# Kernel optimization log

Hardware: AMD Instinct MI355X
Metric: run time of the kernel (lower is better)

## Reference

```python
import numpy as np
import jax
import jax.numpy as jnp
from jax import lax

D_MODEL = 1024
BATCH = 8
SEQ = 8192
DEPTH = 2
DEC_BATCH = 8
DEC_SEQ = 32
PAST_LEN = 4096

CHUNK = 64
Q_BLOCK = 128
N_EVEN = (DEPTH + 1) // 2
N_ODD = DEPTH // 2
RET_H = 4
RET_D = 128
RET_W = RET_H * RET_D
ROPE_BASE = 10000.0
FOX_H = 8
FOX_D = 64
FOX_W = FOX_H * FOX_D
AB_IN = 4 * RET_W + 3 * FOX_W + FOX_H
AB_OUT = RET_W + FOX_W
S5_GROUP = 16
S5_G = D_MODEL // S5_GROUP
S5_P = 64
DT_MIN = 1e-3
DT_MAX = 1e-1
MEM_LEN = 256
X_H = 4
X_D = D_MODEL // X_H
D_FF = 4 * D_MODEL
EPS = 1e-6
NEG_INF = -1e30
F32 = jnp.float32


def _rmsnorm(x, w):
    xf = x.astype(F32)
    y = xf * lax.rsqrt(jnp.mean(xf * xf, axis=-1, keepdims=True) + EPS)
    return y * w.astype(F32)


def _rotary(x, pos):
    half = x.shape[-1] // 2
    inv = ROPE_BASE ** (-jnp.arange(half, dtype=F32) / half)
    ang = pos.astype(F32)[:, None] * inv[None, :]
    cos = jnp.cos(ang)[None, :, None, :]
    sin = jnp.sin(ang)[None, :, None, :]
    xf = x.astype(F32)
    x1, x2 = xf[..., :half], xf[..., half:]
    return jnp.concatenate([x1 * cos - x2 * sin, x2 * cos + x1 * sin], axis=-1)


def _head_groupnorm(o, w):
    mu = jnp.mean(o, axis=-1, keepdims=True)
    var = jnp.mean(jnp.square(o - mu), axis=-1, keepdims=True)
    return (o - mu) * lax.rsqrt(var + EPS) * w.astype(F32)


def _retention(q, k, v, s0, chunk):
    B, T, H, d = q.shape
    n = T // chunk
    qc = q.reshape(B, n, chunk, H, d)
    kc = k.reshape(B, n, chunk, H, d)
    vc = v.reshape(B, n, chunk, H, d)
    lg = jnp.log(1.0 - 2.0 ** (-5.0 - jnp.arange(H, dtype=F32)))
    idx = jnp.arange(chunk, dtype=F32)
    dec_in = jnp.exp(lg[:, None, None] * jnp.abs(idx[:, None] - idx[None, :]))
    w_q = jnp.exp(lg[None, :] * (idx[:, None] + 1.0))
    w_k = jnp.exp(lg[None, :] * (chunk - 1.0 - idx[:, None]))
    scores = jnp.einsum('bnihd,bnjhd->bnhij', qc, kc) * dec_in
    intra = jnp.einsum('bnhij,bnjhe->bnihe', scores, vc)
    kv = jnp.einsum('bnjhd,bnjhe->nbhde', kc * w_k[:, :, None], vc)
    decay_chunk = jnp.exp(lg * chunk)[None, :, None, None]

    def step(s, kv_c):
        return s * decay_chunk + kv_c, s

    s_fin, s_before = lax.scan(step, s0, kv)
    inter = jnp.einsum('bnihd,nbhde->bnihe', qc * w_q[:, :, None], s_before)
    return (intra + inter).reshape(B, T, H, d), s_fin


def _fox_attend(q, k, v, cq, ck, qpos, kpos):
    s = jnp.einsum('bqhd,bkhd->bhqk', q, k).astype(F32) * (FOX_D ** -0.5)
    s = s + jnp.swapaxes(cq, 1, 2)[..., :, None] - jnp.swapaxes(ck, 1, 2)[..., None, :]
    s = jnp.where(kpos[None, :] <= qpos[:, None], s, NEG_INF)
    p = jax.nn.softmax(s, axis=-1)
    return jnp.einsum('bhqk,bkhd->bqhd', p.astype(v.dtype), v)


def _fox_prompt(q, k, v, logf):
    B, T, H, Dh = q.shape
    c = jnp.cumsum(logf, axis=1)
    kpos = jnp.arange(T)

    def block(i):
        start = i * Q_BLOCK
        qb = lax.dynamic_slice_in_dim(q, start, Q_BLOCK, axis=1)
        cb = lax.dynamic_slice_in_dim(c, start, Q_BLOCK, axis=1)
        return _fox_attend(qb, k, v, cb, c, start + jnp.arange(Q_BLOCK), kpos)

    out = lax.map(block, jnp.arange(T // Q_BLOCK))
    return jnp.moveaxis(out, 0, 1).reshape(B, T, H, Dh)


def _fox_sample(q, k, v, logf, k_past, v_past, logf_past):
    L = q.shape[1]
    P = k_past.shape[1]
    k_all = jnp.concatenate([k_past.astype(k.dtype), k], axis=1)
    v_all = jnp.concatenate([v_past.astype(v.dtype), v], axis=1)
    c = jnp.cumsum(jnp.concatenate([logf_past.astype(F32), logf], axis=1), axis=1)
    return _fox_attend(q, k_all, v_all, c[:, P:], c, P + jnp.arange(L), jnp.arange(P + L))


def _ab_mixer(h, pos, p, e, st):
    B, T, _ = h.shape
    z = h @ p['w_in_ab'][e]
    splits = [RET_W, 2 * RET_W, 3 * RET_W, 4 * RET_W,
              4 * RET_W + FOX_W, 4 * RET_W + 2 * FOX_W, 4 * RET_W + 3 * FOX_W]
    rq, rk, rv, rg, fq, fk, fv, fl = jnp.split(z, splits, axis=-1)
    rq = _rotary(rq.reshape(B, T, RET_H, RET_D), pos)
    rk = _rotary(rk.reshape(B, T, RET_H, RET_D), pos) * (RET_D ** -0.5)
    rv = rv.reshape(B, T, RET_H, RET_D).astype(F32)
    if st is None:
        s0 = jnp.zeros((B, RET_H, RET_D, RET_D), F32)
        blk = CHUNK
    else:
        s0 = st['ret'][e].astype(F32)
        blk = T
    ro, s_new = _retention(rq, rk, rv, s0, blk)
    ro = _head_groupnorm(ro, p['ret_gn_w'][e]).reshape(B, T, RET_W) * jax.nn.silu(rg.astype(F32))
    fq = fq.reshape(B, T, FOX_H, FOX_D)
    fk = fk.reshape(B, T, FOX_H, FOX_D)
    fv = fv.reshape(B, T, FOX_H, FOX_D)
    logf = jax.nn.log_sigmoid(fl.astype(F32) + p['b_fox_f'][e].astype(F32))
    if st is None:
        fo = _fox_prompt(fq, fk, fv, logf)
    else:
        fo = _fox_sample(fq, fk, fv, logf, st['fox_k'][e], st['fox_v'][e], st['fox_logf'][e])
    mixed = jnp.concatenate([ro.astype(h.dtype), fo.reshape(B, T, FOX_W).astype(h.dtype)], axis=-1)
    return mixed @ p['w_out_ab'][e], (s_new, fk, fv, logf)


def _s5_discretize(lam_re, lam_im, log_dt, b_re, b_im):
    lam_re = lam_re.astype(F32)
    lam_im = lam_im.astype(F32)
    dt = jnp.exp(log_dt.astype(F32))[:, None]
    mag = jnp.exp(lam_re * dt)
    a_re = mag * jnp.cos(lam_im * dt)
    a_im = mag * jnp.sin(lam_im * dt)
    den = lam_re * lam_re + lam_im * lam_im
    num_re = a_re - 1.0
    f_re = (num_re * lam_re + a_im * lam_im) / den
    f_im = (a_im * lam_re - num_re * lam_im) / den
    b_re = b_re.astype(F32)
    b_im = b_im.astype(F32)
    bb_re = f_re[..., None] * b_re - f_im[..., None] * b_im
    bb_im = f_re[..., None] * b_im + f_im[..., None] * b_re
    return a_re, a_im, bb_re, bb_im


def _s5_combine(e1, e2):
    a1r, a1i, b1r, b1i = e1
    a2r, a2i, b2r, b2i = e2
    return (a2r * a1r - a2i * a1i, a2r * a1i + a2i * a1r,
            a2r * b1r - a2i * b1i + b2r, a2r * b1i + a2i * b1r + b2i)


def _s5_mixer(h, p, o, st):
    B, T, _ = h.shape
    u = (h @ p['w_in_c'][o]).astype(F32).reshape(B, T, S5_G, S5_GROUP)
    a_re, a_im, bb_re, bb_im = _s5_discretize(p['s5_lambda_re'][o], p['s5_lambda_im'][o],
                                              p['s5_log_dt'][o], p['s5_b_re'][o], p['s5_b_im'][o])
    bu_re = jnp.einsum('gpc,btgc->btgp', bb_re, u)
    bu_im = jnp.einsum('gpc,btgc->btgp', bb_im, u)
    if st is not None:
        x0_re = st['s5_re'][o].astype(F32)
        x0_im = st['s5_im'][o].astype(F32)
        bu_re = bu_re.at[:, 0].add(a_re * x0_re - a_im * x0_im)
        bu_im = bu_im.at[:, 0].add(a_re * x0_im + a_im * x0_re)
    A_re = jnp.broadcast_to(a_re, bu_re.shape)
    A_im = jnp.broadcast_to(a_im, bu_im.shape)
    _, _, xr, xi = lax.associative_scan(_s5_combine, (A_re, A_im, bu_re, bu_im), axis=1)
    c_re = p['s5_c_re'][o].astype(F32)
    c_im = p['s5_c_im'][o].astype(F32)
    y = (jnp.einsum('gcp,btgp->btgc', c_re, xr) - jnp.einsum('gcp,btgp->btgc', c_im, xi)
         + p['s5_d'][o].astype(F32) * u)
    y = y.reshape(B, T, D_MODEL).astype(h.dtype)
    g = y @ p['w_glu'][o]
    out = g[..., :D_MODEL] * jax.nn.sigmoid(g[..., D_MODEL:])
    return out, (xr[:, -1], xi[:, -1])


def _memory_kv(mem, norm_w, w_k, w_v):
    B, M, _ = mem.shape
    m = _rmsnorm(mem, norm_w).astype(mem.dtype)
    return (m @ w_k).reshape(B, M, X_H, X_D), (m @ w_v).reshape(B, M, X_H, X_D)


def _cross_attn(h, mk, mv, w_q, w_o):
    B, T, _ = h.shape
    q = (h @ w_q).reshape(B, T, X_H, X_D)
    s = jnp.einsum('bthd,bmhd->bhtm', q, mk.astype(q.dtype)).astype(F32) * (X_D ** -0.5)
    pr = jax.nn.softmax(s, axis=-1)
    o = jnp.einsum('bhtm,bmhd->bthd', pr.astype(h.dtype), mv.astype(h.dtype))
    return o.reshape(B, T, D_MODEL) @ w_o


def _sq_relu_mlp(h, w_up, w_down):
    return jnp.square(jax.nn.relu(h @ w_up)) @ w_down


def _run_group(x, pos, p, mem=None, st=None):
    dt = x.dtype
    new = {'ret': [], 'fox_k': [], 'fox_v': [], 'fox_logf': [], 's5_re': [], 's5_im': [],
           'mem_k': [], 'mem_v': []}
    for layer in range(DEPTH):
        g = p['norm_w'][layer]
        h = _rmsnorm(x, g[0]).astype(dt)
        if layer % 2 == 0:
            mix, (s_ret, fk, fv, flf) = _ab_mixer(h, pos, p, layer // 2, st)
            new['ret'].append(s_ret)
            new['fox_k'].append(fk)
            new['fox_v'].append(fv)
            new['fox_logf'].append(flf)
        else:
            mix, (sr, si) = _s5_mixer(h, p, layer // 2, st)
            new['s5_re'].append(sr)
            new['s5_im'].append(si)
        x = x + _rmsnorm(mix, g[1]).astype(dt)
        h = _rmsnorm(x, g[2]).astype(dt)
        if st is None:
            mk, mv = _memory_kv(mem, p['mem_norm_w'][layer], p['w_xk'][layer], p['w_xv'][layer])
            new['mem_k'].append(mk)
            new['mem_v'].append(mv)
        else:
            mk, mv = st['mem_k'][layer], st['mem_v'][layer]
        x = x + _rmsnorm(_cross_attn(h, mk, mv, p['w_xq'][layer], p['w_xo'][layer]), g[3]).astype(dt)
        h = _rmsnorm(x, g[4]).astype(dt)
        x = x + _rmsnorm(_sq_relu_mlp(h, p['w_up'][layer], p['w_down'][layer]), g[5]).astype(dt)
    return x, new


def setup_inputs(seed: int = 0) -> dict:
    key = jax.random.key(seed)
    ks = jax.random.split(key, 40)
# ... rest of the reference not shown
```

## Files before the change

kernel.hip:

```cpp
#include <hip/hip_runtime.h>
#include <hip/hip_cooperative_groups.h>
#include <cstdio>
#include <cstdint>
namespace cg = cooperative_groups;
namespace pg8 {
#define PG8_LAS __attribute__((address_space(3)))
typedef unsigned short bf16_t;
typedef short bf16x8 __attribute__((ext_vector_type(8)));
typedef float f32x4 __attribute__((ext_vector_type(4)));
typedef unsigned u32x4 __attribute__((ext_vector_type(4)));
constexpr int BM = 256, BK = 64, HALF = 128, HTB = HALF * BK * 2  , STAGE_BYTES = 8 * HTB, NXCD = 8, WGM = 8;

__host__ __device__ __forceinline__ int lds_byte(int r, int c) { const int st = (r >> 4) * 2 + (c >> 5), rr = r & 15, cc = c & 31, ob = rr * 64 + cc * 2; return st * 1024 + (ob ^ (((ob >> 9) & 1) << 5)); }
__host__ __device__ __forceinline__ void stage_rc(int b, int& R, int& C) { const int st = b / 1024, sb = b % 1024, swz = sb ^ (((sb >> 9) & 1) << 5); R = (st >> 1) * 16 + swz / 64; C = (st & 1) * 32 + (swz % 64) / 2; }
__host__ __device__ __forceinline__ int perm32(int rho) { const int n = rho >> 4, i = rho & 15; return 8 * (i >> 2) + 4 * n + (i & 3); }

struct Unit { int pm, pn; };
struct Gemm { const bf16_t* A; const bf16_t* Bt; int M, N, K; };

struct StaticOrder {
    int nM, nN, nwg, G, c;
    __host__ __device__ void init(int M, int N, int G_, int c_) { nM = M / BM; nN = N / BM; nwg = nM * nN; G = G_; c = c_; }
    __host__ __device__ bool next(int i, Unit& u) const {
        const long L = (long)i * G + c; if (L >= nwg) return false;
// ... 450 lines not shown
    }
    if (OUT == 0) { const float rx = rsqrtf(wave_sum(s2) * (1.f / 1024.f) + EPS); if (lane == 0) rs[row] = rx; }
}
template <int IN, int OUT> __device__ __forceinline__ void resnorm_phase(const bf16_t* mix, const float* xp, const float* xs, bf16_t* xb, const float* ga, float* rs, float* yout, int gw, int ngw, int lane) {
    int row = gw * 2;
    if (row >= R) return;
    RnRow a0, a1, b0, b1;
    rn_load<IN>(a0, mix, xp, xs, xb, row, lane); rn_load<IN>(a1, mix, xp, xs, xb, row + 1, lane);
    for (;;) {
        const int nrow = row + ngw * 2;
        const bool more = nrow < R;
        if (more) { rn_load<IN>(b0, mix, xp, xs, xb, nrow, lane); rn_load<IN>(b1, mix, xp, xs, xb, nrow + 1, lane); }
        rn_proc<OUT>(a0, ga, xb, rs, yout, row, lane); rn_proc<OUT>(a1, ga, xb, rs, yout, row + 1, lane);
        if (!more) break;
        a0 = b0; a1 = b1; row = nrow;
    }
}

__device__ __forceinline__ float ret_lg2(int h) { return __log2f(1.f - ex2((float)(-5 - h))); }
__device__ __forceinline__ void ret_passA(const Params& P, int wid, int lane) {
    bf16_t* B = (bf16_t*)(P.ws + WS_B);
    bf16_t* KV = (bf16_t*)(P.ws + WS_C);
    bf16_t* KVS = (bf16_t*)(P.ws + WS_KVS);
    const int l32 = lane & 31, hh = lane >> 5;
    const int mt = wid >> 1, nt0 = (wid & 1) * 2;
    for (int u = blockIdx.x; u < 4096 + 32; u += gridDim.x) {
        const bool samp = u >= 4096;
        f32x16 d0 = {}, d1 = {};
        if (!samp) {
            const bf16_t* vt = B + B_VT + (size_t)u * 8192; const bf16_t* kt = B + B_KT + (size_t)u * 8192;
#pragma unroll
            for (int ks = 0; ks < 4; ++ks) {
                const bf16x8 a = *(const bf16x8*)(vt + (32 * mt + l32) * 64 + 16 * ks + 8 * hh);
                const bf16x8 b0 = *(const bf16x8*)(kt + (32 * nt0 + l32) * 64 + 16 * ks + 8 * hh);
                const bf16x8 b1 = *(const bf16x8*)(kt + (32 * nt0 + 32 + l32) * 64 + 16 * ks + 8 * hh);
                d0 = MFMA32(a, b0, d0); d1 = MFMA32(a, b1, d1);
            }
            bf16_t* o = KV + (size_t)u * 16384;
#pragma unroll
            for (int r = 0; r < 16; ++r) { const int e = 32 * mt + (r & 3) + 8 * (r >> 2) + 4 * hh; o[e * 128 + 32 * nt0 + l32] = f2bf(d0[r]); o[e * 128 + 32 * nt0 + 32 + l32] = f2bf(d1[r]); }
        } else {
            const int bh = u - 4096, hd = bh & 3;
            const bf16_t* vt = B + B_VTS + (size_t)bh * 4096; const bf16_t* kt = B + B_KTS + (size_t)bh * 4096;
#pragma unroll
            for (int ks = 0; ks < 2; ++ks) {
                const bf16x8 a = *(const bf16x8*)(vt + (32 * mt + l32) * 32 + 16 * ks + 8 * hh);
                const bf16x8 b0 = *(const bf16x8*)(kt + (32 * nt0 + l32) * 32 + 16 * ks + 8 * hh);
                const bf16x8 b1 = *(const bf16x8*)(kt + (32 * nt0 + 32 + l32) * 32 + 16 * ks + 8 * hh);
                d0 = MFMA32(a, b0, d0); d1 = MFMA32(a, b1, d1);
            }
            const float g32 = ex2(ret_lg2(hd) * 32.f);
            const float* s0 = P.in[2] + (size_t)bh * 16384; float* so = P.out + O_RSS + (size_t)bh * 16384; bf16_t* sb = KVS + (size_t)bh * 16384;
#pragma unroll
            for (int r = 0; r < 16; ++r) {
                const int e = 32 * mt + (r & 3) + 8 * (r >> 2) + 4 * hh;
#pragma unroll
                for (int q = 0; q < 2; ++q) {
                    const int dp = 32 * nt0 + 32 * q + l32, d = (dp >> 1) + 64 * (dp & 1);
                    const float s = s0[d * 128 + e];
                    so[d * 128 + e] = s * g32 + (q ? d1[r] : d0[r]);
                    sb[e * 128 + dp] = f2bf(s);
                }
            }
        }
    }
}
__device__ __forceinline__ void ret_passB(const Params& P, int tid) {
    unsigned* KV = (unsigned*)(P.ws + WS_C);
    for (int i = blockIdx.x * 512 + tid; i < 32 * 8192; i += gridDim.x * 512) {
        const int bh = i >> 13, idx = i & 8191;
        const float dec = ex2(ret_lg2(bh & 3) * 64.f);
        unsigned* p = KV + (size_t)bh * 128 * 8192 + idx;
        float s0 = 0.f, s1 = 0.f;
        for (int n0 = 0; n0 < 128; n0 += 16) {
            unsigned v[16];
#pragma unroll
            for (int k = 0; k < 16; ++k) v[k] = p[(size_t)(n0 + k) * 8192];
#pragma unroll
            for (int k = 0; k < 16; ++k) { p[(size_t)(n0 + k) * 8192] = pk2(s0, s1); s0 = s0 * dec + bflo(v[k]); s1 = s1 * dec + bfhi(v[k]); }
        }
        const int e = idx >> 6, dp = (idx & 63) * 2;
        float* so = P.out + O_RSP + (size_t)bh * 16384;
        so[(dp >> 1) * 128 + e] = s0;
        so[((dp >> 1) + 64) * 128 + e] = s1;
    }
}
template <int L> __device__ __forceinline__ void ret_unitC(const Params& P, LAS float* red, int bh, int n, int wid, int lane) {
    const bf16_t* B = (const bf16_t*)(P.ws + WS_B);
    const int l32 = lane & 31, hh = lane >> 5, hd = bh & 3, b = bh >> 2;
    const int et = wid >> 1, it = wid & 1;
    const bool act = (L == 64) || (it == 0);
    const int row0 = (L == 64) ? (b * T + n * 64) : (RP + b * 32);
    const bf16_t* sbef = (L == 64) ? (const bf16_t*)(P.ws + WS_C) + (size_t)(bh * 128 + n) * 16384 : (const bf16_t*)(P.ws + WS_KVS) + (size_t)bh * 16384;
    const bf16_t* vt = (L == 64) ? B + B_VT + (size_t)(bh * 128 + n) * 8192 : B + B_VTS + (size_t)bh * 4096;
    const float lg2 = ret_lg2(hd);
    const int i = 32 * it + l32;
    f32x16 acc = {};
    float s1 = 0.f, s2 = 0.f;
    if (act) {
        bf16x8 qf[8];
#pragma unroll
        for (int ks = 0; ks < 8; ++ks) qf[ks] = *(const bf16x8*)(B + B_RQ + (size_t)(row0 + i) * 512 + hd * 128 + 16 * ks + 8 * hh);
#pragma unroll
        for (int ks = 0; ks < 8; ++ks) { const bf16x8 a = *(const bf16x8*)(sbef + (32 * et + l32) * 128 + 16 * ks + 8 * hh); acc = MFMA32(a, qf[ks], acc); }
        acc = acc * ex2(lg2 * (float)(i + 1));
#pragma unroll
        for (int jt = 0; jt < L / 32; ++jt) {
            f32x16 sc = {};
#pragma unroll
            for (int ks = 0; ks < 8; ++ks) { const bf16x8 a = *(const bf16x8*)(B + B_RK + (size_t)(row0 + 32 * jt + l32) * 512 + hd * 128 + 16 * ks + 8 * hh); sc = MFMA32(a, qf[ks], sc); }
#pragma unroll
            for (int r = 0; r < 16; ++r) { const int j = 32 * jt + (r & 3) + 8 * (r >> 2) + 4 * hh; const int dd = i > j ? i - j : j - i; sc[r] = sc[r] * ex2(lg2 * (float)dd); }
#pragma unroll
            for (int s = 0; s < 2; ++s) {
                u32x4 pw; pw.x = pk2(sc[8 * s], sc[8 * s + 1]); pw.y = pk2(sc[8 * s + 2], sc[8 * s + 3]); pw.z = pk2(sc[8 * s + 4], sc[8 * s + 5]); pw.w = pk2(sc[8 * s + 6], sc[8 * s + 7]);
                const bf16x8 pf = __builtin_bit_cast(bf16x8, pw);
                const bf16_t* vb = vt + (32 * et + l32) * L + 32 * jt + 16 * s + 4 * hh;
                const u32x2 lo = *(const u32x2*)vb, hi = *(const u32x2*)(vb + 8);
                const u32x4 vw = {lo.x, lo.y, hi.x, hi.y};
                acc = MFMA32(__builtin_bit_cast(bf16x8, vw), pf, acc);
            }
        }
#pragma unroll
        for (int r = 0; r < 16; ++r) { s1 += acc[r]; s2 += acc[r] * acc[r]; }
        s1 += __shfl_xor(s1, 32); s2 += __shfl_xor(s2, 32);
        if (hh == 0) { red[et * 64 + i] = s1; red[256 + et * 64 + i] = s2; }
    }
    __syncthreads();
    if (act) {
        const float t1 = red[i] + red[64 + i] + red[128 + i] + red[192 + i];
        const float t2 = red[256 + i] + red[320 + i] + red[384 + i] + red[448 + i];
        const float mu = t1 * (1.f / 128.f), var = fmaxf(t2 * (1.f / 128.f) - mu * mu, 0.f), rstd = rsqrtf(var + EPS);
        const float* gw = P.in[14] + hd * 128;
        bf16_t* mixed = MIXED;
#pragma unroll
        for (int g = 0; g < 4; ++g) {
            const int e = 32 * et + 8 * g + 4 * hh;
            const f32x4 w4 = *(const f32x4*)(gw + e);
            const u32x2 gt = *(const u32x2*)(B + B_RG + (size_t)(row0 + i) * 512 + hd * 128 + e);
            f32x4 o;
            o.x = (acc[4 * g] - mu) * rstd * w4.x * bflo(gt.x); o.y = (acc[4 * g + 1] - mu) * rstd * w4.y * bfhi(gt.x);
            o.z = (acc[4 * g + 2] - mu) * rstd * w4.z * bflo(gt.y); o.w = (acc[4 * g + 3] - mu) * rstd * w4.w * bfhi(gt.y);
            u32x2 w; w.x = pk2(o.x, o.y); w.y = pk2(o.z, o.w);
            *(u32x2*)(mixed + (size_t)(row0 + i) * 1024 + hd * 128 + e) = w;
        }
    }
    __syncthreads();
}

struct FoxUnit { const bf16_t* Q; const bf16_t* K; const bf16_t* VT; const float* c2; bf16_t* O; int vtp, qpos0, nq, ntiles, Tk; };
constexpr int FOX_BUF = 18432, FOX_VOFF = 9216, FOX_COFF = 17920;
__device__ __forceinline__ void fox_unit(LAS unsigned char* lds, const FoxUnit U, int tid, int wid, int lane) {
    const int l32 = lane & 31, hh = lane >> 5;
    const bool active = wid * 32 < U.nq;
    bf16x8 qf[4];
#pragma unroll
    for (int s = 0; s < 4; ++s) qf[s] = active ? *(const bf16x8*)(U.Q + (size_t)(wid * 32 + l32) * 512 + 16 * s + 8 * hh) : (bf16x8){0, 0, 0, 0, 0, 0, 0, 0};
    const int wq_lo = U.qpos0 + wid * 32, wq_hi = wq_lo + 31, qpos = wq_lo + l32;
    float m = -INFINITY, l = 0.f; f32x16 o0 = {}, o1 = {};
    const int srow = tid >> 3, sch = tid & 7;
    u32x4 kr, vr; float cr = 0.f;
#define FOX_LOAD(t) do { int key_ = (t) * 64 + srow; key_ = key_ < U.Tk ? key_ : U.Tk - 1; kr = *(const u32x4*)(U.K + (size_t)key_ * 512 + sch * 8); \
        vr = *(const u32x4*)(U.VT + (size_t)srow * U.vtp + (t) * 64 + sch * 8); \
        if (tid < 64) { int kc_ = (t) * 64 + tid; kc_ = kc_ < U.Tk ? kc_ : U.Tk - 1; cr = U.c2[kc_]; } } while (0)
#define FOX_STORE(bi) do { LAS unsigned char* kb_ = lds + (bi) * FOX_BUF; *(LAS u32x4*)(kb_ + srow * 144 + sch * 16) = kr; \
        *(LAS u32x2*)(kb_ + FOX_VOFF + srow * 136 + sch * 16) = (u32x2){vr.x, vr.y}; *(LAS u32x2*)(kb_ + FOX_VOFF + srow * 136 + sch * 16 + 8) = (u32x2){vr.z, vr.w}; \
        if (tid < 64) *(LAS float*)(kb_ + FOX_COFF + tid * 4) = -cr; } while (0)
    FOX_LOAD(0); FOX_STORE(0);
    __syncthreads();
    for (int t = 0; t < U.ntiles; ++t) {
        const bool more = t + 1 < U.ntiles;
        if (more) FOX_LOAD(t + 1);
        if (active && t * 64 <= wq_hi) {
            LAS unsigned char* kb = lds + (t & 1) * FOX_BUF;
            f32x16 p0, p1;
#pragma unroll
            for (int g = 0; g < 4; ++g) {
                const f32x4 c0 = *(LAS f32x4*)(kb + FOX_COFF + (8 * g + 4 * hh) * 4), c1 = *(LAS f32x4*)(kb + FOX_COFF + (32 + 8 * g + 4 * hh) * 4);
                p0[4 * g] = c0.x; p0[4 * g + 1] = c0.y; p0[4 * g + 2] = c0.z; p0[4 * g + 3] = c0.w;
                p1[4 * g] = c1.x; p1[4 * g + 1] = c1.y; p1[4 * g + 2] = c1.z; p1[4 * g + 3] = c1.w;
            }
#pragma unroll
            for (int s = 0; s < 4; ++s) {
                const bf16x8 a0 = *(LAS bf16x8*)(kb + l32 * 144 + (2 * s + hh) * 16), a1 = *(LAS bf16x8*)(kb + (32 + l32) * 144 + (2 * s + hh) * 16);
                p0 = MFMA32(a0, qf[s], p0); p1 = MFMA32(a1, qf[s], p1);
            }
            if (t * 64 + 63 > wq_lo) {
#pragma unroll
                for (int r = 0; r < 16; ++r) { const int key = t * 64 + (r & 3) + 8 * (r >> 2) + 4 * hh; if (key > qpos) p0[r] = -INFINITY; if (key + 32 > qpos) p1[r] = -INFINITY; }
            }
            float mx = fmaxf(p0[0], p1[0]);
#pragma unroll
            for (int r = 1; r < 16; ++r) mx = fmaxf(mx, fmaxf(p0[r], p1[r]));
            mx = fmaxf(mx, __shfl_xor(mx, 32));
            const float mn = fmaxf(m, mx), alpha = ex2(m - mn); m = mn;
            float rs = 0.f;
#pragma unroll
            for (int r = 0; r < 16; ++r) { p0[r] = ex2(p0[r] - mn); p1[r] = ex2(p1[r] - mn); rs += p0[r] + p1[r]; }
            l = l * alpha + rs; o0 = o0 * alpha; o1 = o1 * alpha;
#pragma unroll
            for (int s = 0; s < 4; ++s) {
                u32x4 pw;
                if (s < 2) { pw.x = pk2(p0[8 * s], p0[8 * s + 1]); pw.y = pk2(p0[8 * s + 2], p0[8 * s + 3]); pw.z = pk2(p0[8 * s + 4], p0[8 * s + 5]); pw.w = pk2(p0[8 * s + 6], p0[8 * s + 7]); }
                else { const int q = 8 * (s - 2); pw.x = pk2(p1[q], p1[q + 1]); pw.y = pk2(p1[q + 2], p1[q + 3]); pw.z = pk2(p1[q + 4], p1[q + 5]); pw.w = pk2(p1[q + 6], p1[q + 7]); }
                const bf16x8 pf = __builtin_bit_cast(bf16x8, pw);
                LAS unsigned char* vb = kb + FOX_VOFF + l32 * 136 + (16 * s + 4 * hh) * 2;
                const u32x2 a = *(LAS u32x2*)vb, b = *(LAS u32x2*)(vb + 16), c = *(LAS u32x2*)(vb + 32 * 136), d = *(LAS u32x2*)(vb + 32 * 136 + 16);
                const u32x4 v0 = {a.x, a.y, b.x, b.y}, v1 = {c.x, c.y, d.x, d.y};
                o0 = MFMA32(__builtin_bit_cast(bf16x8, v0), pf, o0); o1 = MFMA32(__builtin_bit_cast(bf16x8, v1), pf, o1);
            }
        }
        if (more) FOX_STORE((t + 1) & 1);
        __syncthreads();
    }
#undef FOX_LOAD
#undef FOX_STORE
    if (active) {
        const float inv = 1.f / (l + __shfl_xor(l, 32));
        bf16_t* op = U.O + (size_t)(wid * 32 + l32) * 1024 + 4 * hh;
#pragma unroll
        for (int g = 0; g < 4; ++g) {
            u32x2 w; w.x = pk2(o0[4 * g] * inv, o0[4 * g + 1] * inv); w.y = pk2(o0[4 * g + 2] * inv, o0[4 * g + 3] * inv); *(u32x2*)(op + 8 * g) = w;
            w.x = pk2(o1[4 * g] * inv, o1[4 * g + 1] * inv); w.y = pk2(o1[4 * g + 2] * inv, o1[4 * g + 3] * inv); *(u32x2*)(op + 32 + 8 * g) = w;
        }
    }
}
__device__ __forceinline__ void fox_phase(const Params& P, LAS unsigned char* lds, int tid, int wid, int lane) {
    const bf16_t* B = (const bf16_t*)(P.ws + WS_B);
    bf16_t* mixed = MIXED;
    for (int it = blockIdx.x; it < 1024 + 64; it += gridDim.x) {
        if (it < 1024) {
            const int bh = it >> 4, pi = it & 15, b = bh >> 3, hd = bh & 7;
#pragma unroll 1
            for (int k = 0; k < 2; ++k) {
                const int qb = k ? 31 - pi : pi;
                FoxUnit U;
                U.Q = B + B_FQ + (size_t)(b * T + qb * 256) * 512 + hd * 64; U.K = B + B_FK + (size_t)b * T * 512 + hd * 64;
                U.VT = B + B_FVT + (size_t)(b * 512 + hd * 64) * T; U.c2 = (const float*)(P.ws + WS_C2P) + (size_t)bh * T;
                U.O = mixed + (size_t)(b * T + qb * 256) * 1024 + 512 + hd * 64; U.vtp = T; U.qpos0 = qb * 256; U.nq = 256; U.ntiles = 4 * (qb + 1); U.Tk = T;
                fox_unit(lds, U, tid, wid, lane);
            }
        } else {
            const int bh = it - 1024, b = bh >> 3, hd = bh & 7;
            FoxUnit U;
            U.Q = B + B_FQ + (size_t)(RP + b * 32) * 512 + hd * 64; U.K = (const bf16_t*)(P.ws + WS_FKS) + (size_t)b * TKS * 512 + hd * 64;
            U.VT = (const bf16_t*)(P.ws + WS_FVTS) + (size_t)(b * 512 + hd * 64) * TKS; U.c2 = (const float*)(P.ws + WS_C2S) + (size_t)bh * TKS;
            U.O = mixed + (size_t)(RP + b * 32) * 1024 + 512 + hd * 64; U.vtp = TKS; U.qpos0 = PAST; U.nq = 32; U.ntiles = 65; U.Tk = TKS;
            fox_unit(lds, U, tid, wid, lane);
        }
    }
}

constexpr int XA_BUF = 16896;
__device__ __forceinline__ void xattn_unit(LAS unsigned char* lds, const bf16_t* Q, const bf16_t* Kb, const bf16_t* VTb, bf16_t* O, int nwaves, int tid, int wid, int lane) {
    const int l32 = lane & 31, hh = lane >> 5;
    const bool active = wid < nwaves;
    bf16x8 qf[16];
#pragma unroll
    for (int s = 0; s < 16; ++s) qf[s] = active ? *(const bf16x8*)(Q + (size_t)(wid * 32 + l32) * 1024 + 16 * s + 8 * hh) : (bf16x8){0, 0, 0, 0, 0, 0, 0, 0};
    f32x16 S[4];
    bf16x8 pf[16];
    float m1 = 0.f, l1 = 0.f, a1 = 0.f, a2 = 0.f;
    u32x4 r0, r1;
    const int i0 = tid, i1 = tid + 512;
    const bf16_t* g0 = Kb + (size_t)(i0 >> 5) * 1024 + (i0 & 31) * 8; const bf16_t* g1 = Kb + (size_t)(i1 >> 5) * 1024 + (i1 & 31) * 8;
    const bf16_t* h0 = VTb + (size_t)(i0 >> 5) * 256 + (i0 & 31) * 8; const bf16_t* h1 = VTb + (size_t)(i1 >> 5) * 256 + (i1 & 31) * 8;
#define XA_LOAD(tt) do { if ((tt) < 8) { r0 = *(const u32x4*)g0; r1 = *(const u32x4*)g1; g0 += 32 * 1024; g1 += 32 * 1024; asm volatile("" : "+v"(g0), "+v"(g1)); } \
        else { r0 = *(const u32x4*)h0; r1 = *(const u32x4*)h1; h0 += 32 * 256; h1 += 32 * 256; asm volatile("" : "+v"(h0), "+v"(h1)); } } while (0)
#define XA_STORE(bi) do { LAS unsigned char* b_ = lds + (bi) * XA_BUF; *(LAS u32x4*)(b_ + (i0 >> 5) * 528 + (i0 & 31) * 16) = r0; *(LAS u32x4*)(b_ + (i1 >> 5) * 528 + (i1 & 31) * 16) = r1; } while (0)
#define XA_HALF(hf, mm, ll) do { float mx_ = S[0][0]; \
        _Pragma("unroll") for (int k = 0; k < 4; ++k) _Pragma("unroll") for (int r = 0; r < 16; ++r) mx_ = fmaxf(mx_, S[k][r]); \
        mx_ = fmaxf(mx_, __shfl_xor(mx_, 32)); float l_ = 0.f; \
        _Pragma("unroll") for (int k = 0; k < 4; ++k) { \
            _Pragma("unroll") for (int r = 0; r < 16; ++r) { S[k][r] = ex2(S[k][r] - mx_); l_ += S[k][r]; } \
            _Pragma("unroll") for (int s = 0; s < 2; ++s) { u32x4 pw; pw.x = pk2(S[k][8 * s], S[k][8 * s + 1]); pw.y = pk2(S[k][8 * s + 2], S[k][8 * s + 3]); pw.z = pk2(S[k][8 * s + 4], S[k][8 * s + 5]); pw.w = pk2(S[k][8 * s + 6], S[k][8 * s + 7]); \
                pf[8 * (hf) + 2 * k + s] = __builtin_bit_cast(bf16x8, pw); } } \
        mm = mx_; ll = l_ + __shfl_xor(l_, 32); } while (0)
    XA_LOAD(0); XA_STORE(0);
    __syncthreads();
#pragma unroll
    for (int tt = 0; tt < 16; ++tt) {
        if (tt + 1 < 16) XA_LOAD(tt + 1);
        LAS unsigned char* buf = lds + (tt & 1) * XA_BUF;
        if (active) {
            if (tt < 8) {
                f32x16 s = {};
#pragma unroll
                for (int k = 0; k < 16; ++k) { const bf16x8 a = *(LAS bf16x8*)(buf + l32 * 528 + (2 * k + hh) * 16); s = MFMA32(a, qf[k], s); }
                S[tt & 3] = s;
                if (tt == 3) XA_HALF(0, m1, l1);
                if (tt == 7) {
                    float m2, l2; XA_HALF(1, m2, l2);
                    const float mm = fmaxf(m1, m2); a1 = ex2(m1 - mm); a2 = ex2(m2 - mm);
                    const float inv = 1.f / (a1 * l1 + a2 * l2); a1 *= inv; a2 *= inv;
                }
            } else {
                f32x16 o1 = {}, o2 = {};
#pragma unroll
                for (int k = 0; k < 16; ++k) {
                    LAS unsigned char* vb = buf + l32 * 528 + (16 * k + 4 * hh) * 2;
                    const u32x2 a = *(LAS u32x2*)vb, b = *(LAS u32x2*)(vb + 16);
                    const u32x4 vw = {a.x, a.y, b.x, b.y};
                    if (k < 8) o1 = MFMA32(__builtin_bit_cast(bf16x8, vw), pf[k], o1); else o2 = MFMA32(__builtin_bit_cast(bf16x8, vw), pf[k], o2);
                }
                bf16_t* op = O + (size_t)(wid * 32 + l32) * 1024 + 32 * (tt - 8) + 4 * hh;
#pragma unroll
                for (int g = 0; g < 4; ++g) { u32x2 w; w.x = pk2(o1[4 * g] * a1 + o2[4 * g] * a2, o1[4 * g + 1] * a1 + o2[4 * g + 1] * a2); w.y = pk2(o1[4 * g + 2] * a1 + o2[4 * g + 2] * a2, o1[4 * g + 3] * a1 + o2[4 * g + 3] * a2); *(u32x2*)(op + 8 * g) = w; }
            }
        }
        if (tt + 1 < 16) XA_STORE((tt + 1) & 1);
        __syncthreads();
    }
#undef XA_HALF
#undef XA_LOAD
#undef XA_STORE
}
__device__ __forceinline__ void xattn_phase(const Params& P, LAS unsigned char* lds, int layer, int tid, int wid, int lane) {
    const bf16_t* XQ = (const bf16_t*)(P.ws + WS_B);
    bf16_t* XO = (bf16_t*)(P.ws + WS_B) + B_X2;
    const bf16_t* MK = (const bf16_t*)(P.ws + WS_MEMK); const bf16_t* MVT = (const bf16_t*)(P.ws + WS_MEMVT);
    for (int it = blockIdx.x; it < 1024 + 32; it += gridDim.x) {
        int row0, set, hd, nw;
        if (it < 1024) { const int pm = it >> 2; hd = it & 3; row0 = pm * 256; set = layer * 16 + (pm >> 5); nw = 8; }
        else { const int q = it - 1024, b = q >> 2; hd = q & 3; row0 = RP + b * 32; set = layer * 16 + 8 + b; nw = 1; }
        xattn_unit(lds, XQ + (size_t)row0 * 1024 + hd * 256, MK + (size_t)set * 262144 + hd * 256, MVT + ((size_t)set * 1024 + hd * 256) * 256, XO + (size_t)row0 * 1024 + hd * 256, nw, tid, wid, lane);
    }
}

__device__ __forceinline__ void s5_run(LAS unsigned char* wl, const bf16_t* U, bf16_t* Y, int row0, int L, int g, f32x2 a, float& xr, float& xi, bool outp,
                                       const bf16_t* SB5, const bf16_t* SC5, const float* s5d, int lane) {
    const int l32 = lane & 31, hh = lane >> 5, l16 = lane & 15, q4 = lane >> 4;
    bf16x8 bfr[4], cfr[4];
#pragma unroll
    for (int k = 0; k < 4; ++k) { bfr[k] = *(const bf16x8*)(SB5 + ((size_t)(g * 4 + k) * 64 + lane) * 8); cfr[k] = *(const bf16x8*)(SC5 + ((size_t)(g * 4 + k) * 64 + lane) * 8); }
    const f32x4 dv = *(const f32x4*)(s5d + g * 16 + 4 * q4);
    for (int sc = 0; sc < L / 32; ++sc) {
        const int r0 = row0 + sc * 32;
        const bf16x8 uf = *(const bf16x8*)(U + (size_t)(r0 + l32) * 1024 + g * 16 + 8 * hh);
        const f32x16 z = {};
        const f32x16 d0 = MFMA32(uf, bfr[0], z), d1 = MFMA32(uf, bfr[1], z), d2 = MFMA32(uf, bfr[2], z), d3 = MFMA32(uf, bfr[3], z);
#pragma unroll
        for (int r = 0; r < 16; ++r) {
            const int tok = (r & 3) + 8 * (r >> 2) + 4 * hh;
            *(LAS f32x2*)(wl + tok * 528 + l32 * 8) = (f32x2){d0[r], d2[r]};
            *(LAS f32x2*)(wl + tok * 528 + (32 + l32) * 8) = (f32x2){d1[r], d3[r]};
        }
        LDSBAR();
#pragma unroll
        for (int t0 = 0; t0 < 32; t0 += 8) {
            f32x2 bu[8]; float xo_[8];
#pragma unroll
            for (int k = 0; k < 8; ++k) bu[k] = *(LAS f32x2*)(wl + (t0 + k) * 528 + lane * 8);
            LDSBAR();
#pragma unroll
            for (int k = 0; k < 8; ++k) {
                const float nr = a.x * xr - a.y * xi + bu[k].x, ni = a.x * xi + a.y * xr + bu[k].y;
                xr = nr; xi = ni; xo_[k] = __uint_as_float(pk2(xr, xi));
            }
            if (outp) {
#pragma unroll
                for (int k = 0; k < 8; ++k) *(LAS float*)(wl + (t0 + k) * 528 + lane * 4) = xo_[k];
            }
        }
        LDSBAR();
        if (outp) {
#pragma unroll
            for (int tb = 0; tb < 2; ++tb) {
                f32x4 acc = {0.f, 0.f, 0.f, 0.f};
#pragma unroll
                for (int ks = 0; ks < 4; ++ks) { const bf16x8 xf = *(LAS bf16x8*)(wl + (16 * tb + l16) * 528 + (32 * ks + 8 * q4) * 2); acc = MFMA16(cfr[ks], xf, acc); }
                const size_t off = (size_t)(r0 + 16 * tb + l16) * 1024 + g * 16 + 4 * q4;
                const u32x2 uu = *(const u32x2*)(U + off);
                f32x4 y; y.x = acc.x + dv.x * bflo(uu.x); y.y = acc.y + dv.y * bfhi(uu.x); y.z = acc.z + dv.z * bflo(uu.y); y.w = acc.w + dv.w * bfhi(uu.y);
                u32x2 w; w.x = pk2(y.x, y.y); w.y = pk2(y.z, y.w);
                *(u32x2*)(Y + off) = w;
            }
        }
        LDSBAR();
    }
}
constexpr int S5_NSEG = 16, S5_LSEG = 512;
__device__ __forceinline__ void s5_phase(const Params& P, LAS unsigned char* lds, int pass, int wid, int lane) {
    const bf16_t* U = (const bf16_t*)(P.ws + WS_B);
    bf16_t* Y = (bf16_t*)(P.ws + WS_B) + B_X2;
    const f32x2* S5A = (const f32x2*)(P.ws + WS_S5T); const f32x2* S5AL = S5A + 4096;
    const bf16_t* SB5 = (const bf16_t*)(P.ws + WS_S5T + 65536); const bf16_t* SC5 = SB5 + 131072;
    f32x2* LE = (f32x2*)(P.ws + WS_LE);
    LAS unsigned char* wl = lds + wid * 16896;
    const int nunits = (pass == 1) ? 8 * (S5_NSEG - 1) * 8 : 8 * S5_NSEG * 8 + 64;
    for (int it = blockIdx.x; it < nunits; it += gridDim.x) {
        if (pass == 1) {
            const int g8 = it & 7, seg = (it >> 3) % (S5_NSEG - 1), b = (it >> 3) / (S5_NSEG - 1), g = g8 * 8 + wid;
            float xr = 0.f, xi = 0.f;
            s5_run(wl, U, Y, b * T + seg * S5_LSEG, S5_LSEG, g, S5A[g * 64 + lane], xr, xi, false, SB5, SC5, P.in[24], lane);
            LE[((size_t)(b * S5_NSEG + seg) * 64 + g) * 64 + lane] = (f32x2){xr, xi};
        } else if (it < 8 * S5_NSEG * 8) {
            const int g8 = it & 7, seg = (it >> 3) & (S5_NSEG - 1), b = it >> 7, g = g8 * 8 + wid;
            const f32x2 aL = S5AL[g * 64 + lane];
            float xr = 0.f, xi = 0.f;
            for (int s = 0; s < seg; ++s) { const f32x2 le = LE[((size_t)(b * S5_NSEG + s) * 64 + g) * 64 + lane]; const float nr = aL.x * xr - aL.y * xi + le.x, ni = aL.x * xi + aL.y * xr + le.y; xr = nr; xi = ni; }
            s5_run(wl, U, Y, b * T + seg * S5_LSEG, S5_LSEG, g, S5A[g * 64 + lane], xr, xi, true, SB5, SC5, P.in[24], lane);
            if (seg == S5_NSEG - 1) { P.out[O_S5RP + (size_t)(b * 64 + g) * 64 + lane] = xr; P.out[O_S5IP + (size_t)(b * 64 + g) * 64 + lane] = xi; }
// ... 286 lines not shown
```

Measured before the change: 6.818 ms.

## Process two 32-row query tiles per wave in forgetting attention to reuse K/V tiles

Each wave in the forgetting-attention unit now handles 64 query rows as two 32-row sub-tiles, so every K and V fragment read from LDS feeds twice as many MFMAs. The work unit grows from 256 to 512 query rows with 8 key tiles per query block, and the persistent-loop iteration is rewritten to pair balanced blocks (pi and 15-pi). The aim is to halve per-query K/V staging and LDS traffic. In exchange it uses more registers for the extra accumulators and query fragments, which may lower occupancy, and the coarser units may cause load imbalance.

Result: no change. 6.794 ms (-0.4%).

```diff
diff --git a/kernel.hip b/kernel.hip
--- a/kernel.hip
+++ b/kernel.hip
@@ -626,12 +626,17 @@
 constexpr int FOX_BUF = 18432, FOX_VOFF = 9216, FOX_COFF = 17920;
 __device__ __forceinline__ void fox_unit(LAS unsigned char* lds, const FoxUnit U, int tid, int wid, int lane) {
     const int l32 = lane & 31, hh = lane >> 5;
-    const bool active = wid * 32 < U.nq;
-    bf16x8 qf[4];
-#pragma unroll
-    for (int s = 0; s < 4; ++s) qf[s] = active ? *(const bf16x8*)(U.Q + (size_t)(wid * 32 + l32) * 512 + 16 * s + 8 * hh) : (bf16x8){0, 0, 0, 0, 0, 0, 0, 0};
-    const int wq_lo = U.qpos0 + wid * 32, wq_hi = wq_lo + 31, qpos = wq_lo + l32;
-    float m = -INFINITY, l = 0.f; f32x16 o0 = {}, o1 = {};
+    const int wrow = wid * 64;
+    const bool active = wrow < U.nq;
+    const bool act1 = wrow + 32 < U.nq;
+    bf16x8 qf[2][4];
+#pragma unroll
+    for (int qt = 0; qt < 2; ++qt)
+#pragma unroll
+        for (int s = 0; s < 4; ++s) qf[qt][s] = (qt == 0 ? active : act1) ? *(const bf16x8*)(U.Q + (size_t)(wrow + 32 * qt + l32) * 512 + 16 * s + 8 * hh) : (bf16x8){0, 0, 0, 0, 0, 0, 0, 0};
+    const int wq_lo = U.qpos0 + wrow, wq_hi = wq_lo + (act1 ? 63 : 31);
+    float mrun[2] = {-INFINITY, -INFINITY}, lrun[2] = {0.f, 0.f};
+    f32x16 o0[2] = {{}, {}}, o1[2] = {{}, {}};
     const int srow = tid >> 3, sch = tid & 7;
     u32x4 kr, vr; float cr = 0.f;
 #define FOX_LOAD(t) do { int key_ = (t) * 64 + srow; key_ = key_ < U.Tk ? key_ : U.Tk - 1; kr = *(const u32x4*)(U.K + (size_t)key_ * 512 + sch * 8); \
@@ -647,41 +652,51 @@
         if (more) FOX_LOAD(t + 1);
         if (active && t * 64 <= wq_hi) {
             LAS unsigned char* kb = lds + (t & 1) * FOX_BUF;
-            f32x16 p0, p1;
-#pragma unroll
-            for (int g = 0; g < 4; ++g) {
-                const f32x4 c0 = *(LAS f32x4*)(kb + FOX_COFF + (8 * g + 4 * hh) * 4), c1 = *(LAS f32x4*)(kb + FOX_COFF + (32 + 8 * g + 4 * hh) * 4);
-                p0[4 * g] = c0.x; p0[4 * g + 1] = c0.y; p0[4 * g + 2] = c0.z; p0[4 * g + 3] = c0.w;
-                p1[4 * g] = c1.x; p1[4 * g + 1] = c1.y; p1[4 * g + 2] = c1.z; p1[4 * g + 3] = c1.w;
+            bf16x8 pf[2][4];
+#pragma unroll
+            for (int qt = 0; qt < 2; ++qt) {
+                __builtin_amdgcn_sched_barrier(0);
+                f32x16 p0, p1;
+#pragma unroll
+                for (int g = 0; g < 4; ++g) {
+                    const f32x4 c0 = *(LAS f32x4*)(kb + FOX_COFF + (8 * g + 4 * hh) * 4), c1 = *(LAS f32x4*)(kb + FOX_COFF + (32 + 8 * g + 4 * hh) * 4);
+                    p0[4 * g] = c0.x; p0[4 * g + 1] = c0.y; p0[4 * g + 2] = c0.z; p0[4 * g + 3] = c0.w;
+                    p1[4 * g] = c1.x; p1[4 * g + 1] = c1.y; p1[4 * g + 2] = c1.z; p1[4 * g + 3] = c1.w;
+                }
+#pragma unroll
+                for (int s = 0; s < 4; ++s) {
+                    const bf16x8 a0 = *(LAS bf16x8*)(kb + l32 * 144 + (2 * s + hh) * 16), a1 = *(LAS bf16x8*)(kb + (32 + l32) * 144 + (2 * s + hh) * 16);
+                    p0 = MFMA32(a0, qf[qt][s], p0); p1 = MFMA32(a1, qf[qt][s], p1);
+                }
+                const int qpos = wq_lo + 32 * qt + l32;
+                if (t * 64 + 63 > wq_lo + 32 * qt) {
+#pragma unroll
+                    for (int r = 0; r < 16; ++r) { const int key = t * 64 + (r & 3) + 8 * (r >> 2) + 4 * hh; if (key > qpos) p0[r] = -INFINITY; if (key + 32 > qpos) p1[r] = -INFINITY; }
+                }
+                float mx = fmaxf(p0[0], p1[0]);
+#pragma unroll
+                for (int r = 1; r < 16; ++r) mx = fmaxf(mx, fmaxf(p0[r], p1[r]));
+                mx = fmaxf(mx, __shfl_xor(mx, 32));
+                const float mn = fmaxf(mrun[qt], mx), alpha = ex2(mrun[qt] - mn); mrun[qt] = mn;
+                float rs = 0.f;
+#pragma unroll
+                for (int r = 0; r < 16; ++r) { p0[r] = ex2(p0[r] - mn); p1[r] = ex2(p1[r] - mn); rs += p0[r] + p1[r]; }
+                lrun[qt] = lrun[qt] * alpha + rs; o0[qt] = o0[qt] * alpha; o1[qt] = o1[qt] * alpha;
+#pragma unroll
+                for (int s = 0; s < 4; ++s) {
+                    u32x4 pw;
+                    if (s < 2) { pw.x = pk2(p0[8 * s], p0[8 * s + 1]); pw.y = pk2(p0[8 * s + 2], p0[8 * s + 3]); pw.z = pk2(p0[8 * s + 4], p0[8 * s + 5]); pw.w = pk2(p0[8 * s + 6], p0[8 * s + 7]); }
+                    else { const int q = 8 * (s - 2); pw.x = pk2(p1[q], p1[q + 1]); pw.y = pk2(p1[q + 2], p1[q + 3]); pw.z = pk2(p1[q + 4], p1[q + 5]); pw.w = pk2(p1[q + 6], p1[q + 7]); }
+                    pf[qt][s] = __builtin_bit_cast(bf16x8, pw);
+                }
             }
 #pragma unroll
             for (int s = 0; s < 4; ++s) {
-                const bf16x8 a0 = *(LAS bf16x8*)(kb + l32 * 144 + (2 * s + hh) * 16), a1 = *(LAS bf16x8*)(kb + (32 + l32) * 144 + (2 * s + hh) * 16);
-                p0 = MFMA32(a0, qf[s], p0); p1 = MFMA32(a1, qf[s], p1);
-            }
-            if (t * 64 + 63 > wq_lo) {
-#pragma unroll
-                for (int r = 0; r < 16; ++r) { const int key = t * 64 + (r & 3) + 8 * (r >> 2) + 4 * hh; if (key > qpos) p0[r] = -INFINITY; if (key + 32 > qpos) p1[r] = -INFINITY; }
-            }
-            float mx = fmaxf(p0[0], p1[0]);
-#pragma unroll
-            for (int r = 1; r < 16; ++r) mx = fmaxf(mx, fmaxf(p0[r], p1[r]));
-            mx = fmaxf(mx, __shfl_xor(mx, 32));
-            const float mn = fmaxf(m, mx), alpha = ex2(m - mn); m = mn;
-            float rs = 0.f;
-#pragma unroll
-            for (int r = 0; r < 16; ++r) { p0[r] = ex2(p0[r] - mn); p1[r] = ex2(p1[r] - mn); rs += p0[r] + p1[r]; }
-            l = l * alpha + rs; o0 = o0 * alpha; o1 = o1 * alpha;
-#pragma unroll
-            for (int s = 0; s < 4; ++s) {
-                u32x4 pw;
-                if (s < 2) { pw.x = pk2(p0[8 * s], p0[8 * s + 1]); pw.y = pk2(p0[8 * s + 2], p0[8 * s + 3]); pw.z = pk2(p0[8 * s + 4], p0[8 * s + 5]); pw.w = pk2(p0[8 * s + 6], p0[8 * s + 7]); }
-                else { const int q = 8 * (s - 2); pw.x = pk2(p1[q], p1[q + 1]); pw.y = pk2(p1[q + 2], p1[q + 3]); pw.z = pk2(p1[q + 4], p1[q + 5]); pw.w = pk2(p1[q + 6], p1[q + 7]); }
-                const bf16x8 pf = __builtin_bit_cast(bf16x8, pw);
                 LAS unsigned char* vb = kb + FOX_VOFF + l32 * 136 + (16 * s + 4 * hh) * 2;
                 const u32x2 a = *(LAS u32x2*)vb, b = *(LAS u32x2*)(vb + 16), c = *(LAS u32x2*)(vb + 32 * 136), d = *(LAS u32x2*)(vb + 32 * 136 + 16);
                 const u32x4 v0 = {a.x, a.y, b.x, b.y}, v1 = {c.x, c.y, d.x, d.y};
-                o0 = MFMA32(__builtin_bit_cast(bf16x8, v0), pf, o0); o1 = MFMA32(__builtin_bit_cast(bf16x8, v1), pf, o1);
+#pragma unroll
+                for (int qt = 0; qt < 2; ++qt) { o0[qt] = MFMA32(__builtin_bit_cast(bf16x8, v0), pf[qt][s], o0[qt]); o1[qt] = MFMA32(__builtin_bit_cast(bf16x8, v1), pf[qt][s], o1[qt]); }
             }
         }
         if (more) FOX_STORE((t + 1) & 1);
@@ -689,39 +704,40 @@
     }
 #undef FOX_LOAD
 #undef FOX_STORE
-    if (active) {
-        const float inv = 1.f / (l + __shfl_xor(l, 32));
-        bf16_t* op = U.O + (size_t)(wid * 32 + l32) * 1024 + 4 * hh;
-#pragma unroll
-        for (int g = 0; g < 4; ++g) {
-            u32x2 w; w.x = pk2(o0[4 * g] * inv, o0[4 * g + 1] * inv); w.y = pk2(o0[4 * g + 2] * inv, o0[4 * g + 3] * inv); *(u32x2*)(op + 8 * g) = w;
-            w.x = pk2(o1[4 * g] * inv, o1[4 * g + 1] * inv); w.y = pk2(o1[4 * g + 2] * inv, o1[4 * g + 3] * inv); *(u32x2*)(op + 32 + 8 * g) = w;
+#pragma unroll
+    for (int qt = 0; qt < 2; ++qt) {
+        if (qt == 0 ? active : act1) {
+            const float inv = 1.f / (lrun[qt] + __shfl_xor(lrun[qt], 32));
+            bf16_t* op = U.O + (size_t)(wrow + 32 * qt + l32) * 1024 + 4 * hh;
+#pragma unroll
+            for (int g = 0; g < 4; ++g) {
+                u32x2 w; w.x = pk2(o0[qt][4 * g] * inv, o0[qt][4 * g + 1] * inv); w.y = pk2(o0[qt][4 * g + 2] * inv, o0[qt][4 * g + 3] * inv); *(u32x2*)(op + 8 * g) = w;
+                w.x = pk2(o1[qt][4 * g] * inv, o1[qt][4 * g + 1] * inv); w.y = pk2(o1[qt][4 * g + 2] * inv, o1[qt][4 * g + 3] * inv); *(u32x2*)(op + 32 + 8 * g) = w;
+            }
         }
     }
 }
 __device__ __forceinline__ void fox_phase(const Params& P, LAS unsigned char* lds, int tid, int wid, int lane) {
     const bf16_t* B = (const bf16_t*)(P.ws + WS_B);
     bf16_t* mixed = MIXED;
-    for (int it = blockIdx.x; it < 1024 + 64; it += gridDim.x) {
-        if (it < 1024) {
-            const int bh = it >> 4, pi = it & 15, b = bh >> 3, hd = bh & 7;
-#pragma unroll 1
-            for (int k = 0; k < 2; ++k) {
-                const int qb = k ? 31 - pi : pi;
-                FoxUnit U;
-                U.Q = B + B_FQ + (size_t)(b * T + qb * 256) * 512 + hd * 64; U.K = B + B_FK + (size_t)b * T * 512 + hd * 64;
-                U.VT = B + B_FVT + (size_t)(b * 512 + hd * 64) * T; U.c2 = (const float*)(P.ws + WS_C2P) + (size_t)bh * T;
-                U.O = mixed + (size_t)(b * T + qb * 256) * 1024 + 512 + hd * 64; U.vtp = T; U.qpos0 = qb * 256; U.nq = 256; U.ntiles = 4 * (qb + 1); U.Tk = T;
-                fox_unit(lds, U, tid, wid, lane);
-            }
+    for (int it2 = 2 * blockIdx.x; it2 < 1024 + 128; it2 += (it2 < 1024) ? (((it2 & 1) == 0) ? 1 : 2 * (int)gridDim.x - 1) : 2 * (int)gridDim.x) {
+        FoxUnit U;
+        if (it2 < 1024) {
+            const int it = it2 >> 1, k = it2 & 1;
+            const int bh = it >> 3, pi = it & 7, b = bh >> 3, hd = bh & 7;
+            const int qb = k ? 15 - pi : pi;
+            U.Q = B + B_FQ + (size_t)(b * T + qb * 512) * 512 + hd * 64; U.K = B + B_FK + (size_t)b * T * 512 + hd * 64;
+            U.VT = B + B_FVT + (size_t)(b * 512 + hd * 64) * T; U.c2 = (const float*)(P.ws + WS_C2P) + (size_t)bh * T;
+            U.O = mixed + (size_t)(b * T + qb * 512) * 1024 + 512 + hd * 64; U.vtp = T; U.qpos0 = qb * 512; U.nq = 512; U.ntiles = 8 * (qb + 1); U.Tk = T;
         } else {
-            const int bh = it - 1024, b = bh >> 3, hd = bh & 7;
-            FoxUnit U;
+            const int bh = (it2 - 1024) >> 1;
+            const int b = bh >> 3, hd = bh & 7;
             U.Q = B + B_FQ + (size_t)(RP + b * 32) * 512 + hd * 64; U.K = (const bf16_t*)(P.ws + WS_FKS) + (size_t)b * TKS * 512 + hd * 64;
             U.VT = (const bf16_t*)(P.ws + WS_FVTS) + (size_t)(b * 512 + hd * 64) * TKS; U.c2 = (const float*)(P.ws + WS_C2S) + (size_t)bh * TKS;
             U.O = mixed + (size_t)(RP + b * 32) * 1024 + 512 + hd * 64; U.vtp = TKS; U.qpos0 = PAST; U.nq = 32; U.ntiles = 65; U.Tk = TKS;
-            fox_unit(lds, U, tid, wid, lane);
-        }
+        }
+        int tid_ = tid; asm volatile("" : "+v"(tid_));
+        fox_unit(lds, U, tid_, wid, tid_ & 63);
     }
 }
 
```
